# Kernel optimization log

Measured on AMD Instinct MI355X. Metric: run time of the kernel, lower is better.

The kernel has to match this reference:

```python
"""Hybrid bidirectional encoder block (1 layer), parallel head groups (Hymba-style).

Inputs:
  x          (BATCH, SEQ, D_MODEL)          residual stream
  norm_w     (D_MODEL,)                     pre-RMSNorm gain
  w_in       (D_MODEL, IN_WIDTH)            single combined input projection
  q_norm_w   (N_ATTN_HEADS, HEAD_DIM)       per-head query RMSNorm gains
  k_norm_w   (N_ATTN_HEADS, HEAD_DIM)       per-head key RMSNorm gains
  w_fourier  (N_FOURIER_GROUPS, HEAD_DIM, HEAD_DIM) per-group linear map after the 2-D DFT
  w_out      (MIX_WIDTH, D_MODEL)           single output projection
Output:
  y          (BATCH, SEQ, D_MODEL)

Layer: y = x + W_out [ silu(g_f) * Fourier(u_f) ; silu(g_a) * DilatedMix(q,k,v) ]
where (u_f, g_f, q, k, v, g_a) are column partitions of RMSNorm(x) @ W_in.
"""
import jax, jax.numpy as jnp
from jax import lax
import numpy as np

D_MODEL = 1024
BATCH = 8
SEQ = 8192
DEPTH = 1

HEAD_DIM = 64
MIX_WIDTH = D_MODEL
FOURIER_WIDTH = MIX_WIDTH // 2
ATTN_WIDTH = MIX_WIDTH - FOURIER_WIDTH
N_FOURIER_GROUPS = FOURIER_WIDTH // HEAD_DIM
N_SLOTS = ATTN_WIDTH // HEAD_DIM
DILATED_CONFIGS = ((128, 1), (512, 4), (2048, 16))
N_CFG = len(DILATED_CONFIGS)
N_ATTN_HEADS = N_SLOTS * N_CFG
QKV_WIDTH = N_ATTN_HEADS * HEAD_DIM
IN_WIDTH = 2 * FOURIER_WIDTH + 3 * QKV_WIDTH + ATTN_WIDTH
SPLIT_POINTS = tuple(int(p) for p in np.cumsum([FOURIER_WIDTH, FOURIER_WIDTH, QKV_WIDTH, QKV_WIDTH, QKV_WIDTH]))
NORM_EPS = 1e-6
MASK_VALUE = -1e30


def alibi_slopes(n):
    return 2.0 ** (-8.0 * jnp.arange(1, n + 1, dtype=jnp.float32) / n)


def rms_norm(t, w):
    t32 = t.astype(jnp.float32)
    return t32 * lax.rsqrt(jnp.mean(t32 * t32, axis=-1, keepdims=True) + NORM_EPS) * w.astype(jnp.float32)


def dilated_window_attention(q, k, v, window, dilation, slopes):
    """Bidirectional dilated sliding-window attention with ALiBi.

    Query t attends to keys t + j*dilation, |j| <= window / (2*dilation).
    Keys are gathered by stride: the sequence is split into `dilation` residue
    classes; inside each class the pattern is a contiguous band of radius R,
    evaluated with 3 neighbouring key blocks per query block of size R.
    q, k, v: (B, S, H, DH) float32 (q already normed and scaled).
    Returns out (B, S, H, DH) and log softmax denominator lse (B, S, H).
    """
    B, S, H, DH = q.shape
    radius = window // (2 * dilation)
    blk = radius
    L = S // dilation
    N = B * dilation
    nb = -(-L // blk)
    Lp = nb * blk

    def to_sub(t):
        return t.reshape(B, L, dilation, H, DH).transpose(0, 2, 1, 3, 4).reshape(N, L, H, DH)

    qs, ks, vs = to_sub(q), to_sub(k), to_sub(v)
    qb = jnp.pad(qs, ((0, 0), (0, Lp - L), (0, 0), (0, 0))).reshape(N, nb, blk, H, DH)
    pad_kv = ((0, 0), (blk, Lp - L + blk), (0, 0), (0, 0))
    kp = jnp.pad(ks, pad_kv).reshape(N, nb + 2, blk, H, DH)
    vp = jnp.pad(vs, pad_kv).reshape(N, nb + 2, blk, H, DH)
    kb = jnp.concatenate([kp[:, :-2], kp[:, 1:-1], kp[:, 2:]], axis=2)
    vb = jnp.concatenate([vp[:, :-2], vp[:, 1:-1], vp[:, 2:]], axis=2)

    scores = jnp.einsum('nbqhd,nbkhd->nbhqk', qb, kb)
    a = jnp.arange(blk)[:, None]
    c = jnp.arange(3 * blk)[None, :]
    rel = c - blk - a
    key_pos = jnp.arange(nb)[:, None, None] * blk - blk + c[None]
    valid = (jnp.abs(rel)[None] <= radius) & (key_pos >= 0) & (key_pos < L)
    dist = (jnp.abs(rel) * dilation).astype(jnp.float32)
    bias = -slopes[:, None, None] * dist[None]
    scores = jnp.where(valid[None, :, None], scores + bias[None, None], MASK_VALUE)

    m = jnp.max(scores, axis=-1, keepdims=True)
    p = jnp.exp(scores - m)
    s = jnp.sum(p, axis=-1, keepdims=True)
    o = jnp.einsum('nbhqk,nbkhd->nbqhd', p / s, vb)
    lse = (m + jnp.log(s))[..., 0].transpose(0, 1, 3, 2)

    o = o.reshape(N, Lp, H, DH)[:, :L].reshape(B, dilation, L, H, DH).transpose(0, 2, 1, 3, 4).reshape(B, S, H, DH)
    lse = lse.reshape(N, Lp, H)[:, :L].reshape(B, dilation, L, H).transpose(0, 2, 1, 3).reshape(B, S, H)
    return o, lse


def setup_inputs(seed: int = 0) -> dict:
    key = jax.random.key(seed)
    ks = jax.random.split(key, 7)
    x = jax.random.normal(ks[0], (BATCH, SEQ, D_MODEL), jnp.float32)
    norm_w = 1.0 + 0.02 * jax.random.normal(ks[1], (D_MODEL,), jnp.float32)
    w_in = jax.random.normal(ks[2], (D_MODEL, IN_WIDTH), jnp.float32) * D_MODEL ** -0.5
    q_norm_w = 1.0 + 0.02 * jax.random.normal(ks[3], (N_ATTN_HEADS, HEAD_DIM), jnp.float32)
    k_norm_w = 1.0 + 0.02 * jax.random.normal(ks[4], (N_ATTN_HEADS, HEAD_DIM), jnp.float32)
    w_fourier = jax.random.normal(ks[5], (N_FOURIER_GROUPS, HEAD_DIM, HEAD_DIM), jnp.float32) * HEAD_DIM ** -0.5
    w_out = jax.random.normal(ks[6], (MIX_WIDTH, D_MODEL), jnp.float32) * MIX_WIDTH ** -0.5
    return {"x": x, "norm_w": norm_w, "w_in": w_in, "q_norm_w": q_norm_w,
            "k_norm_w": k_norm_w, "w_fourier": w_fourier, "w_out": w_out}


def reference(x, norm_w, w_in, q_norm_w, k_norm_w, w_fourier, w_out):
    B, S, _ = x.shape
    slopes = alibi_slopes(N_SLOTS)
    h = x.astype(jnp.float32)
    for _layer in range(DEPTH):
        hn = rms_norm(h, norm_w)
        proj = hn @ w_in.astype(jnp.float32)
        u_f, g_f, q, k, v, g_a = jnp.split(proj, SPLIT_POINTS, axis=-1)

        u_f = u_f.reshape(B, S, N_FOURIER_GROUPS, HEAD_DIM)
        f = jnp.fft.fft2(u_f, axes=(1, 3), norm="ortho").real.astype(jnp.float32)
        f = jnp.einsum('bsgc,gcd->bsgd', f, w_fourier.astype(jnp.float32)).reshape(B, S, FOURIER_WIDTH)
        y_f = f * jax.nn.silu(g_f)

        q = rms_norm(q.reshape(B, S, N_ATTN_HEADS, HEAD_DIM), q_norm_w) * HEAD_DIM ** -0.5
        k = rms_norm(k.reshape(B, S, N_ATTN_HEADS, HEAD_DIM), k_norm_w)
        v = v.reshape(B, S, N_ATTN_HEADS, HEAD_DIM)
        outs, lses = [], []
        for c, (window, dilation) in enumerate(DILATED_CONFIGS):
            sl = slice(c * N_SLOTS, (c + 1) * N_SLOTS)
            o_c, lse_c = dilated_window_attention(q[:, :, sl], k[:, :, sl], v[:, :, sl], window, dilation, slopes)
            outs.append(o_c)
            lses.append(lse_c)
        alpha = jax.nn.softmax(jnp.stack(lses, axis=0), axis=0)
        o = jnp.sum(alpha[..., None] * jnp.stack(outs, axis=0), axis=0).reshape(B, S, ATTN_WIDTH)
        y_a = o * jax.nn.silu(g_a)

        mixed = jnp.concatenate([y_f, y_a], axis=-1) @ w_out.astype(jnp.float32)
        h = h + mixed
    return h.astype(x.dtype)
```

## Files before the change

kernel.hip:

```cpp
#include <hip/hip_runtime.h>
#include <hip/hip_cooperative_groups.h>
#include <cstdio>
#include <cstdint>
namespace cg = cooperative_groups;
namespace pg8 {
#define PG8_LAS __attribute__((address_space(3)))
typedef unsigned short bf16_t;
typedef short bf16x8 __attribute__((ext_vector_type(8)));
typedef float f32x4 __attribute__((ext_vector_type(4)));
typedef unsigned u32x4 __attribute__((ext_vector_type(4)));
constexpr int BM = 256, BK = 64, HALF = 128, HTB = HALF * BK * 2  , STAGE_BYTES = 8 * HTB, NXCD = 8, WGM = 8;

__host__ __device__ __forceinline__ int lds_byte(int r, int c) { const int st = (r >> 4) * 2 + (c >> 5), rr = r & 15, cc = c & 31, ob = rr * 64 + cc * 2; return st * 1024 + (ob ^ (((ob >> 9) & 1) << 5)); }
__host__ __device__ __forceinline__ void stage_rc(int b, int& R, int& C) { const int st = b / 1024, sb = b % 1024, swz = sb ^ (((sb >> 9) & 1) << 5); R = (st >> 1) * 16 + swz / 64; C = (st & 1) * 32 + (swz % 64) / 2; }
__host__ __device__ __forceinline__ int perm32(int rho) { const int n = rho >> 4, i = rho & 15; return 8 * (i >> 2) + 4 * n + (i & 3); }

struct Unit { int pm, pn; };
struct Gemm { const bf16_t* A; const bf16_t* Bt; int M, N, K; };

struct StaticOrder {
    int nM, nN, nwg, G, c, rep;
    __host__ __device__ void init(int M, int N, int G_, int c_, int rep_ = 1) { nM = M / BM; nN = N / BM; nwg = nM * nN; G = G_; c = c_; rep = rep_; }
    __host__ __device__ bool next(int i, Unit& u) const {
        const int per = (nwg + G - 1) / G; if (i >= per * rep) return false; const long L = (long)(i % per) * G + c; if (L >= nwg) return false;
// ... 60 lines not shown
        PG8_STAGE(PG8_SB(1, 0), cB + kstep, voffB); PG8_STAGE(PG8_SA(1, 0), cA + kstep, voffA); PG8_STAGE(PG8_SB(1, 1), cB + hstepB + kstep, voffB);
        PG8_WAIT_V(6); PG8_BAR;
    }
    for (;;) {
        const bool has_next = S.next(ui + 1, nxt);
        const char* nA = has_next ? (const char*)g.A + (size_t)nxt.pm * tstep : cA; const char* nB = has_next ? (const char*)g.Bt + (size_t)nxt.pn * tstep : cB;
        for (int t = 0; t < nt; t += 2) {
            const bool last = (t == nt - 2);
            const char* a1 = cA + (size_t)(t + 1) * kstep;
            const char* a2 = last ? nA : cA + (size_t)(t + 2) * kstep; const char* b2 = last ? nB : cB + (size_t)(t + 2) * kstep;
            const char* a3 = a2 + kstep; const char* b3 = b2 + kstep;
            if (last && has_next) S.a_ready(nxt);
            if constexpr (SP2) {
            PG8_LDB(B0, 0, 0); PG8_LDB(B1, 0, 1); PG8_SCHED; PG8_LDA(At, 0, 0); PG8_STAGE(PG8_SA(1, 1), a1 + hstep, voffA);
            PG8_WAIT_V(8); PG8_WAIT_L(0); PG8_BAR; PG8_MMA(0, 0, At, B0); PG8_MMA(0, 1, At, B1); PG8_BAR; PG8_SCHED;
            PG8_LDA(At, 0, 1); PG8_STAGE(PG8_SB(0, 0), b2, voffB); PG8_STAGE(PG8_SB(0, 1), b2 + hstepB, voffB); PG8_STAGE(PG8_SA(0, 0), a2, voffA);
            PG8_WAIT_V(8); PG8_WAIT_L(0); PG8_BAR; PG8_MMA(1, 0, At, B0); PG8_MMA(1, 1, At, B1); PG8_BAR; PG8_SCHED;
            PG8_LDB(B0, 1, 0); PG8_LDB(B1, 1, 1); PG8_SCHED; PG8_LDA(At, 1, 0); PG8_STAGE(PG8_SA(0, 1), a2 + hstep, voffA);
            PG8_WAIT_V(8); PG8_WAIT_L(0); PG8_BAR; PG8_MMA(0, 0, At, B0); PG8_MMA(0, 1, At, B1); PG8_BAR; PG8_SCHED;
            PG8_LDA(At, 1, 1); PG8_STAGE(PG8_SB(1, 0), b3, voffB); PG8_STAGE(PG8_SB(1, 1), b3 + hstepB, voffB); PG8_STAGE(PG8_SA(1, 0), a3, voffA);
            PG8_WAIT_V(8); PG8_WAIT_L(0); PG8_BAR; PG8_MMA(1, 0, At, B0); PG8_MMA(1, 1, At, B1); PG8_BAR; PG8_SCHED;
            } else {
            PG8_LDB(B0, 0, 0); PG8_SCHED; PG8_LDA(At, 0, 0); PG8_STAGE(PG8_SA(1, 1), a1 + hstep, voffA);
            PG8_WAIT_L(8); PG8_BAR; PG8_WAIT_L(0); PG8_MMA(0, 0, At, B0); PG8_BAR; PG8_SCHED;
            PG8_LDB(B1, 0, 1); PG8_STAGE(PG8_SB(0, 0), b2, voffB);
            PG8_BAR; PG8_WAIT_L(0); PG8_MMA(0, 1, At, B1); PG8_BAR;
            PG8_LDA(At, 0, 1); PG8_STAGE(PG8_SA(0, 0), a2, voffA);
            PG8_BAR; PG8_WAIT_L(0); PG8_MMA(1, 0, At, B0); PG8_BAR; PG8_SCHED;
            PG8_STAGE(PG8_SB(0, 1), b2 + hstepB, voffB);
            PG8_WAIT_V(6); PG8_BAR; PG8_MMA(1, 1, At, B1); PG8_BAR;
            PG8_LDB(B0, 1, 0); PG8_SCHED; PG8_LDA(At, 1, 0); PG8_STAGE(PG8_SA(0, 1), a2 + hstep, voffA);
            PG8_WAIT_L(8); PG8_BAR; PG8_WAIT_L(0); PG8_MMA(0, 0, At, B0); PG8_BAR; PG8_SCHED;
            PG8_LDB(B1, 1, 1); PG8_STAGE(PG8_SB(1, 0), b3, voffB);
            PG8_BAR; PG8_WAIT_L(0); PG8_MMA(0, 1, At, B1); PG8_BAR;
            PG8_LDA(At, 1, 1); PG8_STAGE(PG8_SA(1, 0), a3, voffA);
            PG8_BAR; PG8_WAIT_L(0); PG8_MMA(1, 0, At, B0); PG8_BAR; PG8_SCHED;
            PG8_STAGE(PG8_SB(1, 1), b3 + hstepB, voffB);
            PG8_WAIT_V(6); PG8_BAR; PG8_MMA(1, 1, At, B1); PG8_BAR;
            }
        }
        if constexpr (ALIGN_EPI) { if (wr == 0) PG8_BAR; }
        if constexpr (!Epi::AFTER_DRAIN) { E(acc, cur, wr, wc, fr, fq); S.done(cur); }
        if (!has_next) break;
#pragma unroll
        for (int a = 0; a < 2; ++a)
#pragma unroll
            for (int b = 0; b < 2; ++b)
#pragma unroll
                for (int m = 0; m < 4; ++m)
#pragma unroll
                    for (int n = 0; n < 2; ++n) acc[a][b][m][n] = (f32x4){0.f, 0.f, 0.f, 0.f};
        cur = nxt; cA = nA; cB = nB; ++ui;
        if constexpr (ALIGN_EPI) { if (wr == 1) PG8_BAR; }
    }
    PG8_WAIT_V(0);
    if constexpr (!ALIGN_EPI) { if (wr == 0) PG8_BAR; }
    PG8_BAR;
    if constexpr (Epi::AFTER_DRAIN) { E.fused(acc, cur, wr, wc, fr, fq, lds, wid, lane); S.done(cur); }
#undef PG8_SA
#undef PG8_SB
#undef PG8_STAGE
#undef PG8_LDA
#undef PG8_LDB
#undef PG8_MMA
#undef PG8_WAIT_V
#undef PG8_WAIT_L
#undef PG8_BAR
#undef PG8_SCHED
}
}
#define LAS __attribute__((address_space(3)))
typedef unsigned short bf16_t;
typedef short bf16x8 __attribute__((ext_vector_type(8)));
typedef short s16x4 __attribute__((ext_vector_type(4)));
typedef short v4i16_t __attribute__((ext_vector_type(4)));
typedef float f32x4 __attribute__((ext_vector_type(4)));
typedef float f32x16 __attribute__((ext_vector_type(16)));
typedef unsigned u32x4 __attribute__((ext_vector_type(4)));
typedef unsigned u32x2 __attribute__((ext_vector_type(2)));

constexpr int SEQ = 8192, DM = 1024, MTOK = 65536, NIN = 6144, QKVW = 1536;
constexpr size_t WS_WT = 0, WS_WOT = 13631488, WS_RS = 15728640, WS_LSE = 15990784, WS_BAR = 23068672, WS_GMT = 24117248, WS_XB = 33554432, WS_Z = 167772160, WS_G = 301989888,
                 WS_Q = 436207616, WS_K = 637534208, WS_V = 838860800, WS_END = 1040187392;
constexpr int LDS_BYTES = 161856;
constexpr float LOG2E = 1.4426950408889634f;

__device__ __forceinline__ unsigned f2bf(float f) { unsigned u = __builtin_bit_cast(unsigned, f); return (u + 0x7fffu + ((u >> 16) & 1u)) >> 16; }
typedef float f32x2_t __attribute__((ext_vector_type(2))); typedef __bf16 bf16x2_t __attribute__((ext_vector_type(2)));
__device__ __forceinline__ unsigned pk2(float lo, float hi) { f32x2_t v = {lo, hi}; bf16x2_t b = __builtin_convertvector(v, bf16x2_t); return __builtin_bit_cast(unsigned, b); }
__device__ __forceinline__ float bflo(unsigned w) { return __builtin_bit_cast(float, w << 16); }
__device__ __forceinline__ float bfhi(unsigned w) { return __builtin_bit_cast(float, w & 0xffff0000u); }
__device__ __forceinline__ int crow(int r, int hi) { return (r & 3) + 8 * (r >> 2) + 4 * hi; }
__device__ __forceinline__ float wave_sum(float v) {
#pragma unroll
    for (int o = 1; o < 64; o <<= 1) v += __shfl_xor(v, o);
    return v;
}
__device__ __forceinline__ s16x4 trrd(LAS const unsigned char* p) { return __builtin_bit_cast(s16x4, __builtin_amdgcn_ds_read_tr16_b64_v4i16((LAS v4i16_t*)p)); }
__device__ __forceinline__ float silu_f(float v) { return v * __builtin_amdgcn_rcpf(1.f + __builtin_amdgcn_exp2f(-v * LOG2E)); }
#define LDS_WAIT() asm volatile("s_waitcnt lgkmcnt(0)" ::: "memory")
template <int CTRL> __device__ __forceinline__ unsigned dpp_mov(unsigned v) { return (unsigned)__builtin_amdgcn_update_dpp(0, (int)v, CTRL, 0xF, 0xF, true); }
template <int CTRL> __device__ __forceinline__ float dpp_movf(float v) { return __builtin_bit_cast(float, dpp_mov<CTRL>(__builtin_bit_cast(unsigned, v))); }

struct Args { const float *x, *norm_w, *w_in, *qw, *kw, *wf, *w_out; float* out; unsigned char* ws; };

__device__ __forceinline__ void transpose_item(const float* W, int ldw, int ncol0, bf16_t* WT, int row_off, const float* kscale, LAS float* scr, int kb, int nb, int lane) {
    const int k0 = 64 * kb, n0 = 32 * nb;
#pragma unroll 8
    for (int i = 0; i < 32; ++i) { const int kk = 2 * i + (lane >> 5); float v = W[(size_t)(k0 + kk) * ldw + ncol0 + n0 + (lane & 31)]; if (kscale) v *= kscale[k0 + kk]; scr[kk * 33 + (lane & 31)] = v; }
    LDS_WAIT();
    const int c = lane & 7;
#pragma unroll
    for (int j = 0; j < 4; ++j) { const int n = (lane >> 3) + 8 * j; const LAS float* s = scr + (8 * c) * 33 + n;
        u32x4 o; o.x = pk2(s[0 * 33], s[1 * 33]); o.y = pk2(s[2 * 33], s[3 * 33]); o.z = pk2(s[4 * 33], s[5 * 33]); o.w = pk2(s[6 * 33], s[7 * 33]);
        *(u32x4*)(WT + (size_t)(row_off + n0 + n) * 1024 + k0 + 8 * c) = o; }
    LDS_WAIT();
}
__device__ __forceinline__ void gmt_unit(const Args& a, LAS unsigned char* lds, int unit, int tid) {
    bf16_t* GmT = (bf16_t*)(a.ws + WS_GMT);
    LAS float* tab = (LAS float*)lds;
    if (tid < 64) { float sn, cs; sincospif((float)tid * (1.f / 32.f), &sn, &cs); tab[2 * tid] = cs; tab[2 * tid + 1] = sn; }
    __syncthreads();
    const int g = unit >> 2, d = 16 * (unit & 3) + (tid >> 5), c32 = tid & 31;
    float acc[4] = {0.f, 0.f, 0.f, 0.f};
    for (int l = 0; l < 64; ++l) { const float w = a.wf[(size_t)(g * 64 + l) * 64 + d];
#pragma unroll
        for (int e = 0; e < 4; ++e) { const int cc = c32 * 4 + e, c = cc & 63, idx = (l * c) & 63; acc[e] += w * (cc < 64 ? tab[2 * idx] : -tab[2 * idx + 1]); } }
#pragma unroll
    for (int e = 0; e < 4; ++e) GmT[(size_t)(g * 64 + d) * 128 + c32 * 4 + e] = (bf16_t)f2bf(acc[e] * 0.125f);
    __syncthreads();
}
__device__ __forceinline__ void phase0(const Args& a, LAS unsigned char* lds, int tid, int lane, int wave) {
    bf16_t* Wt = (bf16_t*)(a.ws + WS_WT); bf16_t* WoT = (bf16_t*)(a.ws + WS_WOT); bf16_t* xb = (bf16_t*)(a.ws + WS_XB);
    const int G = gridDim.x, bx = blockIdx.x;
    for (int u = bx; u < 32; u += G) gmt_unit(a, lds, u, tid);
    if (bx == G - 1 && wave < 3) {
        for (int hd = wave * 8; hd < wave * 8 + 8; ++hd) {
            float gqm = fabsf(a.qw[hd * 64 + lane]), gkm = fabsf(a.kw[hd * 64 + lane]);
#pragma unroll
            for (int o = 1; o < 64; o <<= 1) { gqm = fmaxf(gqm, __shfl_xor(gqm, o)); gkm = fmaxf(gkm, __shfl_xor(gkm, o)); }
            if (lane == 0) ((float*)(a.ws + WS_RS))[hd] = 8.08f * LOG2E * gqm * gkm;
        }
    }
    LAS float* scr = (LAS float*)(lds + 32768 + wave * 8448);
    const int gw = bx * 8 + wave, NGW = G * 8;
    constexpr int I_IN = 16 * 192, I_OUT = 16 * 32;
    for (int it = gw; it < I_IN + I_OUT; it += NGW) {
        if (it < I_IN) transpose_item(a.w_in, 6144, 0, Wt, 0, a.norm_w, scr, it / 192, it % 192, lane);
        else { const int r = it - I_IN; transpose_item(a.w_out, 1024, 0, WoT, 0, nullptr, scr, r / 32, r % 32, lane); }
    }
    for (int row = gw; row < MTOK; row += 2 * NGW) {
        const int row2 = row + NGW; const bool has2 = row2 < MTOK;
        const f32x4* xr = (const f32x4*)(a.x + (size_t)row * DM) + lane; const f32x4* xr2 = (const f32x4*)(a.x + (size_t)(has2 ? row2 : row) * DM) + lane;
        f32x4 v[4], v2[4]; float s = 0.f, s2 = 0.f;
#pragma unroll
        for (int j = 0; j < 4; ++j) { v[j] = __builtin_nontemporal_load(xr + 64 * j); v2[j] = __builtin_nontemporal_load(xr2 + 64 * j); }
#pragma unroll
        for (int j = 0; j < 4; ++j) { s += (v[j].x * v[j].x + v[j].y * v[j].y) + (v[j].z * v[j].z + v[j].w * v[j].w); s2 += (v2[j].x * v2[j].x + v2[j].y * v2[j].y) + (v2[j].z * v2[j].z + v2[j].w * v2[j].w); }
        s = wave_sum(s); s2 = wave_sum(s2);
        const float r = 1.0f / sqrtf(s * (1.f / DM) + 1e-6f), r2 = 1.0f / sqrtf(s2 * (1.f / DM) + 1e-6f);
        u32x2* o = (u32x2*)(xb + (size_t)row * DM) + lane;
#pragma unroll
        for (int j = 0; j < 4; ++j) { u32x2 w; w.x = pk2(v[j].x * r, v[j].y * r); w.y = pk2(v[j].z * r, v[j].w * r); o[64 * j] = w; }
        if (has2) { u32x2* o2 = (u32x2*)(xb + (size_t)row2 * DM) + lane;
#pragma unroll
            for (int j = 0; j < 4; ++j) { u32x2 w; w.x = pk2(v2[j].x * r2, v2[j].y * r2); w.y = pk2(v2[j].z * r2, v2[j].w * r2); o2[64 * j] = w; } }
    }
// ... 119 lines not shown
    const bf16_t* Y = (const bf16_t*)(a.ws + WS_XB); const bf16_t* Gb = (const bf16_t*)(a.ws + WS_G); bf16_t* ym = (bf16_t*)(a.ws + WS_Z); const bf16_t* GmT = (const bf16_t*)(a.ws + WS_GMT);
    const int h = lane >> 5, l31 = lane & 31, ksub = wave >> 2, mh = (wave >> 1) & 1, nt = wave & 1;
    bf16x8 af[2][8];
#pragma unroll
    for (int z = 0; z < 2; ++z) { const int m = 64 * mh + 32 * z + l31, k2 = m & 63, imrow = m >> 6;
#pragma unroll
      for (int ks = 0; ks < 8; ++ks) { unsigned pw[4];
#pragma unroll
        for (int jj = 0; jj < 4; ++jj) { float vv[2];
#pragma unroll
            for (int e = 0; e < 2; ++e) { const int kk = 16 * ks + 8 * h + 2 * jj + e, ri = kk >> 6, s2 = kk & 63; float sn, cs; sincospif((float)((s2 * k2) & 63) * (1.f / 32.f), &sn, &cs);
                vv[e] = (imrow == 0 ? (ri == 0 ? cs : -sn) : (ri == 0 ? sn : cs)) * 0.125f; }
            pw[jj] = pk2(vv[0], vv[1]); }
        u32x4 t; t.x = pw[0]; t.y = pw[1]; t.z = pw[2]; t.w = pw[3]; af[z][ks] = __builtin_bit_cast(bf16x8, t); } }
    const int q = (lane & 15) >> 2, p = lane & 3, blk = (lane >> 4) & 1;
    LAS const unsigned char* rb = lds + (ksub * 128 + 8 * h + q) * TP + 32 * blk + 8 * p + nt * 64;
    LAS unsigned char* tt = lds + 49152;
    LAS float* ot = (LAS float*)(lds + 83968);
    const int mt2 = wave >> 1, nt2 = wave & 1;
    u32x4 ld[4];
#define DFT2_ISSUE(uu) do { const int dc_ = (uu) & 7, k1p_ = ((uu) >> 3) & 63, b_ = (uu) >> 9; \
        if (k1p_ == 0) { _Pragma("unroll") for (int z_ = 0; z_ < 2; ++z_) { const int ci_ = tid + 512 * z_; const size_t o_ = (size_t)(ci_ >> 3) * 512 + dc_ * 64 + (ci_ & 7) * 8; \
                ld[z_] = __builtin_nontemporal_load((const u32x4*)(Y + ((size_t)(b_ * 128) * 128) * 512 + o_)); ld[2 + z_] = __builtin_nontemporal_load((const u32x4*)(Y + ((size_t)(b_ * 128 + 64) * 128) * 512 + o_)); } } \
        else { const bf16_t* src_ = Y + ((size_t)(b_ * 128 + k1p_) * 128 + (tid >> 3)) * 512 + dc_ * 64 + (tid & 7) * 8; ld[0] = __builtin_nontemporal_load((const u32x4*)src_); ld[1] = __builtin_nontemporal_load((const u32x4*)(src_ + (size_t)64 * 512)); } } while (0)
    if ((int)blockIdx.x < 4096) DFT2_ISSUE((int)blockIdx.x);
    for (int u = blockIdx.x; u < 4096; u += gridDim.x) {
        const int dc = u & 7, k1p = (u >> 3) & 63, b = u >> 9;
        bf16x8 gf[8];
#pragma unroll
        for (int ks = 0; ks < 8; ++ks) gf[ks] = *(const bf16x8*)(GmT + (size_t)(dc * 64 + 32 * nt2 + l31) * 128 + 16 * ks + 8 * h);
        const int k1a = k1p, k1b = k1p == 0 ? 64 : 128 - k1p;
        const int tr_e = tid >> 2, qt_e = tid & 3; const size_t tok_e = (size_t)b * SEQ + ((tr_e >> 6) ? k1b : k1a) + 128 * (tr_e & 63);
        const u32x4 g0 = __builtin_nontemporal_load((const u32x4*)(Gb + tok_e * 1024 + dc * 64 + qt_e * 16)), g1 = __builtin_nontemporal_load((const u32x4*)(Gb + tok_e * 1024 + dc * 64 + qt_e * 16 + 8));
        if (k1p == 0) {
#pragma unroll
            for (int z = 0; z < 2; ++z) { const int ci = tid + 512 * z, row = ci >> 3, ch = ci & 7; *(LAS u32x4*)(lds + row * TP + ch * 16) = ld[z]; *(LAS u32x4*)(lds + (128 + row) * TP + ch * 16) = ld[2 + z]; }
        } else {
            const int s2 = tid >> 3, ch = tid & 7;
            const u32x4 yr = ld[0], yi = ld[1];
            float sn, cs; sincospif((float)s2 * (1.f / 32.f), &sn, &cs);
            u32x4 zr, zi;
#pragma unroll
            for (int e = 0; e < 4; ++e) { const float rl = bflo(yr[e]), rh = bfhi(yr[e]), il = bflo(yi[e]), ih = bfhi(yi[e]);
                zr[e] = pk2(rl * cs + il * sn, rh * cs + ih * sn); zi[e] = pk2(rl * sn - il * cs, rh * sn - ih * cs); }
            *(LAS u32x4*)(lds + s2 * TP + ch * 16) = yr; *(LAS u32x4*)(lds + (64 + s2) * TP + ch * 16) = yi;
            *(LAS u32x4*)(lds + (128 + s2) * TP + ch * 16) = zr; *(LAS u32x4*)(lds + (192 + s2) * TP + ch * 16) = zi;
        }
        __syncthreads();
        if (u + (int)gridDim.x < 4096) DFT2_ISSUE(u + (int)gridDim.x);
        f32x16 acc[2]; acc[0] = f32x16{}; acc[1] = f32x16{};
#pragma unroll
        for (int ks = 0; ks < 8; ++ks) { const s16x4 lo = trrd(rb + ks * 16 * TP), hi = trrd(rb + ks * 16 * TP + 4 * TP);
            const bf16x8 bfr = __builtin_shufflevector(lo, hi, 0, 1, 2, 3, 4, 5, 6, 7);
            acc[0] = __builtin_amdgcn_mfma_f32_32x32x16_bf16(af[0][ks], bfr, acc[0], 0, 0, 0);
            acc[1] = __builtin_amdgcn_mfma_f32_32x32x16_bf16(af[1][ks], bfr, acc[1], 0, 0, 0); }
#pragma unroll
        for (int z = 0; z < 2; ++z)
#pragma unroll
            for (int i = 0; i < 16; ++i) *(LAS bf16_t*)(tt + (ksub * 64 + 32 * z + crow(i, h)) * TTP + (mh * 64 + 32 * nt + l31) * 2) = (bf16_t)f2bf(acc[z][i]);
        __syncthreads();
        f32x16 o2 = f32x16{};
#pragma unroll
        for (int ks = 0; ks < 8; ++ks) { const bf16x8 tf = *(LAS const bf16x8*)(tt + (32 * mt2 + l31) * TTP + (16 * ks + 8 * h) * 2);
            o2 = __builtin_amdgcn_mfma_f32_32x32x16_bf16(tf, gf[ks], o2, 0, 0, 0); }
#pragma unroll
        for (int i = 0; i < 16; ++i) ot[(32 * mt2 + crow(i, h)) * 64 + 32 * nt2 + l31] = o2[i];
        __syncthreads();
        {
            const int tr = tid >> 2, qt = tid & 3, ks2 = tr >> 6, k2 = tr & 63;
            const size_t tok = (size_t)b * SEQ + (ks2 ? k1b : k1a) + 128 * k2;
            const LAS f32x4* op = (const LAS f32x4*)(ot + tr * 64 + qt * 16);
            const f32x4 v0 = op[0], v1 = op[1], v2 = op[2], v3 = op[3];
            u32x4 w0, w1;
            w0.x = pk2(v0.x * bflo(g0.x), v0.y * bfhi(g0.x)); w0.y = pk2(v0.z * bflo(g0.y), v0.w * bfhi(g0.y)); w0.z = pk2(v1.x * bflo(g0.z), v1.y * bfhi(g0.z)); w0.w = pk2(v1.z * bflo(g0.w), v1.w * bfhi(g0.w));
            w1.x = pk2(v2.x * bflo(g1.x), v2.y * bfhi(g1.x)); w1.y = pk2(v2.z * bflo(g1.y), v2.w * bfhi(g1.y)); w1.z = pk2(v3.x * bflo(g1.z), v3.y * bfhi(g1.z)); w1.w = pk2(v3.z * bflo(g1.w), v3.w * bfhi(g1.w));
            *(u32x4*)(ym + tok * 1024 + dc * 64 + qt * 16) = w0; *(u32x4*)(ym + tok * 1024 + dc * 64 + qt * 16 + 8) = w1;
        }
        __syncthreads();
    }
}

constexpr int KP = 144, VP = 192, KROWS = 384, LDS_VOFF = KROWS * KP;
struct AUnit { int b, hd, dil, L, r, i0; };
__device__ __forceinline__ AUnit attn_decode(int n) {
    AUnit w; const int quarter = 3 - n / 1536, m = n % 1536, sub = m & 7; w.hd = (m >> 3) % 24; w.b = m / 192;
    const int cfg = w.hd >> 3;
    const int blk32 = cfg == 0 ? quarter * 8 + sub : (cfg == 1 ? (sub >> 1) * 8 + quarter * 2 + (sub & 1) : (((quarter & 1) * 8 + sub) * 2 + (quarter >> 1)));
    const int dsh = 2 * cfg, nbr = 32 >> dsh; w.dil = 1 << dsh; w.L = SEQ >> dsh; w.r = blk32 / nbr; w.i0 = (blk32 % nbr) * 256; return w;
}
__device__ __forceinline__ void attn_issue(const AUnit& w, const bf16_t* Qb, const bf16_t* Kb, const bf16_t* Vb, int tid, int wave, int lane, u32x4 (&kv)[6], u32x4 (&vv)[6]) {
    const int ch = tid & 7;
#pragma unroll
    for (int i = 0; i < 6; ++i) { const int row = (tid + 512 * i) >> 3; int pk = w.i0 - 64 + row; pk = pk < 0 ? 0 : (pk >= w.L ? w.L - 1 : pk);
        const size_t off = ((size_t)(w.b * 24 + w.hd) * SEQ + (size_t)(w.r * w.L + pk)) * 64 + ch * 8; kv[i] = *(const u32x4*)(Kb + off); vv[i] = *(const u32x4*)(Vb + off); }
}
__device__ __forceinline__ float attn_tile_exp(f32x16& st, int j, float tlf, float bsl, float rlo, float rhi) {
    float sum = 0.f;
#pragma unroll
    for (int i = 0; i < 16; ++i) { const float tmp = (float)(32 * j - 64 + (i & 3) + 8 * (i >> 2)) + tlf;
        float arg = __builtin_fmaf(-bsl, __builtin_fabsf(tmp), st[i]);
        arg = (tmp >= rlo && tmp <= rhi) ? arg : -1.0e30f;
        const float pe = __builtin_amdgcn_exp2f(arg); st[i] = pe; sum += pe; }
    return sum;
}
__device__ __forceinline__ void attn_phase(const Args& a, LAS unsigned char* lds, int tid, int lane, int wave) {
    asm volatile("" : "+v"(tid), "+v"(lane));
    bf16_t* Qb = (bf16_t*)(a.ws + WS_Q); const bf16_t* Kb = (const bf16_t*)(a.ws + WS_K); const bf16_t* Vb = (const bf16_t*)(a.ws + WS_V); float* LSE = (float*)(a.ws + WS_LSE);
    const int h = lane >> 5, l31 = lane & 31;
    const int q = (lane & 15) >> 2, p = lane & 3, blk = (lane >> 4) & 1;
    int u = blockIdx.x;
    u32x4 kv[6], vv[6];
    if (u < 6144) { const AUnit w0 = attn_decode(u); attn_issue(w0, Qb, Kb, Vb, tid, wave, lane, kv, vv); }
    while (u < 6144) {
        const AUnit w = attn_decode(u);
        const int hd = w.hd, slot = hd & 7, L = w.L, i0 = w.i0;
        const int iq = i0 + 32 * wave + l31; const size_t tq = (size_t)w.b * SEQ + (size_t)iq * w.dil + w.r;
        bf16_t* qrow = Qb + ((size_t)(w.b * 24 + hd) * SEQ + (size_t)(w.r * L + iq)) * 64;
        u32x4 qv[4];
#pragma unroll
        for (int ks = 0; ks < 4; ++ks) qv[ks] = *(const u32x4*)(qrow + 16 * ks + 8 * h);
        {
            const int ch = tid & 7;
            const f32x4 g0 = *(const f32x4*)(a.kw + hd * 64 + ch * 8), g1 = *(const f32x4*)(a.kw + hd * 64 + ch * 8 + 4);
#pragma unroll
            for (int i = 0; i < 6; ++i) { const int row = (tid + 512 * i) >> 3;
                const float e0 = bflo(kv[i].x), e1 = bfhi(kv[i].x), e2 = bflo(kv[i].y), e3 = bfhi(kv[i].y), e4 = bflo(kv[i].z), e5 = bfhi(kv[i].z), e6 = bflo(kv[i].w), e7 = bfhi(kv[i].w);
                float ss = (e0 * e0 + e1 * e1) + (e2 * e2 + e3 * e3) + (e4 * e4 + e5 * e5) + (e6 * e6 + e7 * e7);
                ss += dpp_movf<0xB1>(ss); ss += dpp_movf<0x4E>(ss); ss += dpp_movf<0x141>(ss);
                const float rk = __builtin_amdgcn_rsqf(ss * (1.f / 64.f) + 1e-6f);
                u32x4 wv; wv.x = pk2(e0 * rk * g0.x, e1 * rk * g0.y); wv.y = pk2(e2 * rk * g0.z, e3 * rk * g0.w); wv.z = pk2(e4 * rk * g1.x, e5 * rk * g1.y); wv.w = pk2(e6 * rk * g1.z, e7 * rk * g1.w);
                *(LAS u32x4*)(lds + row * KP + ch * 16) = wv;
                *(LAS u32x4*)(lds + LDS_VOFF + row * VP + ch * 16) = vv[i];
                if (i & 1) __builtin_amdgcn_sched_barrier(0); }
        }
        bf16x8 qf[4];
        {
            float ss = 0.f;
#pragma unroll
            for (int ks = 0; ks < 4; ++ks)
#pragma unroll
                for (int e = 0; e < 4; ++e) { const float lo = bflo(qv[ks][e]), hi = bfhi(qv[ks][e]); ss += lo * lo + hi * hi; }
            ss += __shfl_xor(ss, 32);
            const float rq = 0.125f * LOG2E * __builtin_amdgcn_rsqf(ss * (1.f / 64.f) + 1e-6f);
#pragma unroll
            for (int ks = 0; ks < 4; ++ks) { const f32x4 g0 = *(const f32x4*)(a.qw + hd * 64 + 16 * ks + 8 * h), g1 = *(const f32x4*)(a.qw + hd * 64 + 16 * ks + 8 * h + 4); u32x4 wv;
                wv.x = pk2(bflo(qv[ks].x) * rq * g0.x, bfhi(qv[ks].x) * rq * g0.y); wv.y = pk2(bflo(qv[ks].y) * rq * g0.z, bfhi(qv[ks].y) * rq * g0.w);
                wv.z = pk2(bflo(qv[ks].z) * rq * g1.x, bfhi(qv[ks].z) * rq * g1.y); wv.w = pk2(bflo(qv[ks].w) * rq * g1.z, bfhi(qv[ks].w) * rq * g1.w);
                qf[ks] = __builtin_bit_cast(bf16x8, wv); }
        }
        const float mb = ((const float*)(a.ws + WS_RS))[hd];
        __syncthreads();
        const int un = u + gridDim.x;
        if (un < 6144) { const AUnit wn = attn_decode(un); attn_issue(wn, Qb, Kb, Vb, tid, wave, lane, kv, vv); }
        const float bsl = __builtin_amdgcn_exp2f(-(float)(slot + 1)) * (float)w.dil * LOG2E;
        int tl = 4 * h - l31; asm volatile("" : "+v"(tl));
        const float tlf = (float)tl;
        const int lo_i = -iq > -64 ? -iq : -64, hi_i = (L - 1 - iq) < 64 ? (L - 1 - iq) : 64;
        const float rlo = (float)lo_i, rhi = (float)hi_i;
        const int wq0 = i0 + 32 * wave;
        const bool edge = (wq0 < 64) || (wq0 + 32 > L - 64);
        float sum = 0.f;
        f32x16 o[2]; o[0] = f32x16{}; o[1] = f32x16{};
#pragma unroll
        for (int j = 0; j < 5; ++j) {
            f32x16 st;
#pragma unroll
            for (int i = 0; i < 16; ++i) st[i] = -mb;
            LAS const unsigned char* kp = lds + (32 * wave + 32 * j + l31) * KP + 16 * h;
#pragma unroll
            for (int ks = 0; ks < 4; ++ks) { const bf16x8 kf = *(LAS const bf16x8*)(kp + 32 * ks); st = __builtin_amdgcn_mfma_f32_32x32x16_bf16(kf, qf[ks], st, 0, 0, 0); }
            sum += attn_tile_exp(st, j, tlf, bsl, rlo, rhi);
#pragma unroll
            for (int s2 = 0; s2 < 2; ++s2) { u32x4 pw; pw.x = pk2(st[8 * s2 + 0], st[8 * s2 + 1]); pw.y = pk2(st[8 * s2 + 2], st[8 * s2 + 3]); pw.z = pk2(st[8 * s2 + 4], st[8 * s2 + 5]); pw.w = pk2(st[8 * s2 + 6], st[8 * s2 + 7]);
                const bf16x8 pf = __builtin_bit_cast(bf16x8, pw);
                LAS const unsigned char* vp = lds + LDS_VOFF + (32 * wave + 32 * j + 16 * s2 + 4 * h + q) * VP + 32 * blk + 8 * p;
#pragma unroll
                for (int dt = 0; dt < 2; ++dt) { const s16x4 lo = trrd(vp + dt * 64), hi = trrd(vp + 8 * VP + dt * 64);
                    const bf16x8 vf = __builtin_shufflevector(lo, hi, 0, 1, 2, 3, 4, 5, 6, 7);
                    o[dt] = __builtin_amdgcn_mfma_f32_32x32x16_bf16(vf, pf, o[dt], 0, 0, 0); } }
            __builtin_amdgcn_sched_barrier(0);
        }
        sum += __shfl_xor(sum, 32);
        const float inv = __builtin_amdgcn_rcpf(sum);
        {
            LAS unsigned char* ost = lds + 129024 + wave * 4096;
#pragma unroll
            for (int dt = 0; dt < 2; ++dt)
#pragma unroll
                for (int ig = 0; ig < 4; ++ig) { u32x2 wv; wv.x = pk2(o[dt][4 * ig] * inv, o[dt][4 * ig + 1] * inv); wv.y = pk2(o[dt][4 * ig + 2] * inv, o[dt][4 * ig + 3] * inv);
                    const int p8 = 8 * dt + 2 * ig + h; *(LAS u32x2*)(ost + l31 * 128 + 8 * (p8 ^ (l31 & 15))) = wv; }
            asm volatile("s_waitcnt lgkmcnt(0)" ::: "memory");
            bf16_t* obase = qrow - l31 * 64;
#pragma unroll
            for (int it = 0; it < 4; ++it) { const int r = 8 * it + (lane >> 3), c16 = lane & 7;
                u32x4 v = *(LAS const u32x4*)(ost + r * 128 + 16 * (c16 ^ ((r & 15) >> 1)));
                if (r & 1) { const unsigned t0 = v.x, t1 = v.y; v.x = v.z; v.y = v.w; v.z = t0; v.w = t1; }
                *(u32x4*)(obase + (size_t)r * 64 + c16 * 8) = v; asm volatile("" ::: "memory"); }
        }
        if (h == 0) LSE[tq * 24 + hd] = mb + __builtin_amdgcn_logf(sum);
        __syncthreads();
        u = un;
    }
}
__device__ __forceinline__ void merge_phase(const Args& a, int lane, int wave) {
    asm volatile("" : "+v"(lane));
    const bf16_t* Ob = (const bf16_t*)(a.ws + WS_Q); const bf16_t* Gb = (const bf16_t*)(a.ws + WS_G); const float* LSE = (const float*)(a.ws + WS_LSE); bf16_t* ym = (bf16_t*)(a.ws + WS_Z);
    const int gw = blockIdx.x * 8 + wave, NGW = gridDim.x * 8, slot = lane >> 3;
    for (int tok0 = gw; tok0 < MTOK; tok0 += 2 * NGW) {
        u32x4 o0[2], o1[2], o2[2], g[2]; float l0[2], l1[2], l2[2];
#pragma unroll
        for (int z = 0; z < 2; ++z) { int tok = tok0 + z * NGW; tok = tok < MTOK ? tok : tok0;
            l0[z] = LSE[(size_t)tok * 24 + slot]; l1[z] = LSE[(size_t)tok * 24 + 8 + slot]; l2[z] = LSE[(size_t)tok * 24 + 16 + slot];
            const int b = tok >> 13, t = tok & (SEQ - 1), part = lane & 7;
            o0[z] = __builtin_nontemporal_load((const u32x4*)(Ob + ((size_t)(b * 24 + slot) * SEQ + t) * 64 + part * 8));
            o1[z] = __builtin_nontemporal_load((const u32x4*)(Ob + ((size_t)(b * 24 + 8 + slot) * SEQ + (t & 3) * 2048 + (t >> 2)) * 64 + part * 8));
            o2[z] = __builtin_nontemporal_load((const u32x4*)(Ob + ((size_t)(b * 24 + 16 + slot) * SEQ + (t & 15) * 512 + (t >> 4)) * 64 + part * 8));
            g[z] = __builtin_nontemporal_load((const u32x4*)(Gb + (size_t)tok * 1024 + 512 + lane * 8)); }
#pragma unroll
        for (int z = 0; z < 2; ++z) { const int tok = tok0 + z * NGW; if (tok >= MTOK) break;
            const float mx = fmaxf(l0[z], fmaxf(l1[z], l2[z]));
            float w0 = __builtin_amdgcn_exp2f(l0[z] - mx), w1 = __builtin_amdgcn_exp2f(l1[z] - mx), w2 = __builtin_amdgcn_exp2f(l2[z] - mx);
            const float inv = 1.0f / (w0 + w1 + w2); w0 *= inv; w1 *= inv; w2 *= inv;
            u32x4 w;
#pragma unroll
            for (int e = 0; e < 4; ++e) { const float lo = (bflo(o0[z][e]) * w0 + bflo(o1[z][e]) * w1 + bflo(o2[z][e]) * w2) * bflo(g[z][e]); const float hi = (bfhi(o0[z][e]) * w0 + bfhi(o1[z][e]) * w1 + bfhi(o2[z][e]) * w2) * bfhi(g[z][e]); w[e] = pk2(lo, hi); }
            *(u32x4*)(ym + (size_t)tok * 1024 + 512 + lane * 8) = w; }
    }
}

#define XB_TMO      128
#define XB_XCNT(j)  (256  + 64 * (j))
#define XB_XSUB(j)  (1280 + 64 * (j))
#define XB_XGEN(j)  (2304 + 64 * (j))
#define XB_TOP      3328
#define XB_TOPGEN   3392
#define XCD_BAR_WORDS 3456
#define XB_SPIN_CAP (1u << 18)

__device__ __forceinline__ unsigned xb_ld(unsigned* p)              { return __hip_atomic_load(p, __ATOMIC_RELAXED, __HIP_MEMORY_SCOPE_AGENT); }
__device__ __forceinline__ unsigned xb_add(unsigned* p, unsigned v) { return __hip_atomic_fetch_add(p, v, __ATOMIC_RELAXED, __HIP_MEMORY_SCOPE_AGENT); }
__device__ __forceinline__ unsigned xb_xcc_id() { return (unsigned)__builtin_amdgcn_s_getreg((3 << 11) | 20) & 0xFu; }
#define XB_SPIN(cond, bar) do { unsigned _sp = 0; while (cond) { __builtin_amdgcn_s_sleep(1); \
    if ((++_sp & 255u) == 0u) { if (xb_ld(&(bar)[XB_TMO])) break; if (_sp > XB_SPIN_CAP) { atomicAdd(&(bar)[XB_TMO], 1u); break; } } } } while (0)

struct XcdBarrier {
    unsigned* bar; unsigned x;
    volatile LAS unsigned* st;
};

__device__ __forceinline__ XcdBarrier xcd_barrier_post(unsigned* bar, volatile LAS unsigned* st) {
    XcdBarrier b; b.bar = bar; b.x = xb_xcc_id(); b.st = st;
    if (threadIdx.x == 0) (void)xb_add(&bar[XB_XCNT(b.x)], 1u);
    return b;
}
__device__ __forceinline__ void xcd_barrier_complete(unsigned* bar, unsigned x, unsigned& nloc, unsigned& nx) {
    const unsigned G = gridDim.x * gridDim.y * gridDim.z;
    unsigned sum, cnt, mine, sp = 0u;
    for (;;) {
        sum = 0u; cnt = 0u; mine = 0u;
#pragma unroll
        for (unsigned j = 0; j < 16; ++j) { const unsigned c = xb_ld(&bar[XB_XCNT(j)]); sum += c; cnt += (c > 0u) ? 1u : 0u; mine = (j == x) ? c : mine; }
        if (sum == G) break;
        __builtin_amdgcn_s_sleep(1);
        if ((++sp & 255u) == 0u) { if (xb_ld(&bar[XB_TMO])) break; if (sp > XB_SPIN_CAP) { atomicAdd(&bar[XB_TMO], 1u); break; } }
    }
    nloc = mine > 0u ? mine : 1u; nx = cnt > 0u ? cnt : 1u;
}

__device__ __forceinline__ void xcd_barrier(const XcdBarrier& b) {
    asm volatile("s_waitcnt vmcnt(0)" ::: "memory");
    __syncthreads();
    if (threadIdx.x == 0) {
        unsigned* bar = b.bar;
        __builtin_amdgcn_s_waitcnt(0);
        unsigned nloc = b.st[0], nx = b.st[1];
        if (nloc == 0u) { xcd_barrier_complete(bar, b.x, nloc, nx); b.st[0] = nloc; b.st[1] = nx; }
        const unsigned old = xb_add(&bar[XB_XSUB(b.x)], 1u);
        const unsigned gen = old / nloc;
        if (old + 1u == (gen + 1u) * nloc) {
            __builtin_amdgcn_fence(__ATOMIC_RELEASE, "agent");
            asm volatile("s_waitcnt vmcnt(0)" ::: "memory");
            const unsigned og = xb_add(&bar[XB_TOP], 1u);
            const unsigned tg = og / nx;
            if (og + 1u == (tg + 1u) * nx) xb_add(&bar[XB_TOPGEN], 1u);
            else XB_SPIN(xb_ld(&bar[XB_TOPGEN]) == tg, bar);
            __builtin_amdgcn_fence(__ATOMIC_ACQUIRE, "agent");
            xb_add(&bar[XB_XGEN(b.x)], 1u);
            asm volatile("s_waitcnt vmcnt(0)" ::: "memory");
        } else {
            XB_SPIN(xb_ld(&bar[XB_XGEN(b.x)]) == gen, bar);
            __builtin_amdgcn_fence(__ATOMIC_ACQUIRE, "agent");
            asm volatile("s_waitcnt vmcnt(0)" ::: "memory");
        }
    }
    __syncthreads();
}

__global__ void __launch_bounds__(512, 2) mega_fwd(Args a) {
    extern __shared__ __attribute__((aligned(16))) unsigned char lds_raw[];
    LAS unsigned char* lds = (LAS unsigned char*)lds_raw;
    cg::grid_group grid = cg::this_grid();
    const int tid = threadIdx.x, lane = tid & 63, wave = __builtin_amdgcn_readfirstlane(tid >> 6);
    volatile LAS unsigned* bst = (volatile LAS unsigned*)(lds + 161792);
    if (tid < 2) bst[tid] = 0u;
    __syncthreads();
    XcdBarrier bar = xcd_barrier_post((unsigned*)(a.ws + WS_BAR), bst);
    if (a.ws == nullptr) grid.sync();
#ifndef REP0
#define REP0 1
#define REP1 1
#define REPD1 1
#define REPD2 1
#define REPM 1
#define REP4 1
#endif
    for (int rep = 0; rep < REP0; ++rep) phase0(a, lds, tid, lane, wave);
    xcd_barrier(bar);
    {
        pg8::Gemm g{(const pg8::bf16_t*)(a.ws + WS_XB), (const pg8::bf16_t*)(a.ws + WS_WT), MTOK, NIN, DM}; pg8::StaticOrder S; S.init(MTOK, NIN, gridDim.x, (int)blockIdx.x, REP1);
        Epi1 E{(bf16_t*)(a.ws + WS_Z), (bf16_t*)(a.ws + WS_G), (bf16_t*)(a.ws + WS_Q), (bf16_t*)(a.ws + WS_K), (bf16_t*)(a.ws + WS_V)};
        pg8::gemm_phase<Epi1, pg8::StaticOrder, true, true>(lds, g, S, E);
    }
    xcd_barrier(bar);
    attn_phase(a, lds, tid, lane, wave);
    for (int rep = 0; rep < REPD1; ++rep) dft1_phase(a, lds, tid, lane, wave);
    xcd_barrier(bar);
    for (int rep = 0; rep < REPM; ++rep) merge_phase(a, lane, wave);
    for (int rep = 0; rep < REPD2; ++rep) dft2_phase(a, lds, tid, lane, wave);
    xcd_barrier(bar);
    {
        pg8::Gemm g{(const pg8::bf16_t*)(a.ws + WS_Z), (const pg8::bf16_t*)(a.ws + WS_WOT), MTOK, DM, DM}; pg8::StaticOrder S; S.init(MTOK, DM, gridDim.x, (int)blockIdx.x, REP4);
        Epi2 E{a.x, a.out};
        pg8::gemm_phase<Epi2, pg8::StaticOrder, true, true>(lds, g, S, E);
    }
}

extern "C" void kernel_launch(void* const* d_in, const int* in_sizes, int n_in, void* d_out, int out_size, void* d_ws, size_t ws_size, hipStream_t stream) {
    static int grid = 0;
    if (grid == 0) {
        if (n_in != 7 || in_sizes[0] != MTOK * DM || out_size != MTOK * DM || ws_size < WS_END) { fprintf(stderr, "kernel_launch: unexpected shapes / workspace (%d inputs, ws %zu)\n", n_in, ws_size); grid = -1; return; }
        int dev = 0, cus = 0, per_cu = 0;
        hipGetDevice(&dev); hipDeviceGetAttribute(&cus, hipDeviceAttributeMultiprocessorCount, dev);
        hipFuncSetAttribute((const void*)mega_fwd, hipFuncAttributeMaxDynamicSharedMemorySize, LDS_BYTES);
        hipOccupancyMaxActiveBlocksPerMultiprocessor(&per_cu, (const void*)mega_fwd, 512, LDS_BYTES);
        if (per_cu < 1) { fprintf(stderr, "kernel_launch: occupancy query says %d blocks per CU\n", per_cu); per_cu = 1; }
        grid = cus;
        (void)hipGetLastError();
    }
    if (grid < 0) return;
    Args a{};
    a.x = (const float*)d_in[0]; a.norm_w = (const float*)d_in[1]; a.w_in = (const float*)d_in[2]; a.qw = (const float*)d_in[3]; a.kw = (const float*)d_in[4];
    a.wf = (const float*)d_in[5]; a.w_out = (const float*)d_in[6]; a.out = (float*)d_out; a.ws = (unsigned char*)d_ws;
    if (hipMemsetAsync((char*)d_ws + WS_BAR, 0, 16384, stream) != hipSuccess) { fprintf(stderr, "kernel_launch: memset of the barrier words failed\n"); return; }
    void* args[] = {&a};
    hipError_t e = hipLaunchCooperativeKernel((const void*)mega_fwd, dim3(grid), dim3(512), args, LDS_BYTES, stream);
    if (e != hipSuccess) fprintf(stderr, "cooperative launch failed: %s (grid %d)\n", hipGetErrorString(e), grid);
}
```

Before: 1.379 ms.

## Fuse cfg-0 attention with three-way LSE merge and gate, prefetch Q rows

Splits the attention phase in two: the dilated configs (dil 4 and 16) run before the barrier, and the dense cfg-0 heads run after it, where each block merges its fresh output with the stored dilated outputs using LSE-softmax weights, applies the gate and writes the mixed activations directly. This removes the separate merge phase and the store/reload of cfg-0 outputs and LSEs through global memory. It also prefetches the next unit's Q rows early to overlap their latency. The cost is an unbalanced split of attention work across two phases (the fused half does extra loads per row), and slightly more LDS.

Result: no change. 1.377 ms (-0.2%).

```diff
diff --git a/kernel.hip b/kernel.hip
--- a/kernel.hip
+++ b/kernel.hip
@@ -166,7 +166,7 @@
 constexpr int SEQ = 8192, DM = 1024, MTOK = 65536, NIN = 6144, QKVW = 1536;
 constexpr size_t WS_WT = 0, WS_WOT = 13631488, WS_RS = 15728640, WS_LSE = 15990784, WS_BAR = 23068672, WS_GMT = 24117248, WS_XB = 33554432, WS_Z = 167772160, WS_G = 301989888,
                  WS_Q = 436207616, WS_K = 637534208, WS_V = 838860800, WS_END = 1040187392;
-constexpr int LDS_BYTES = 161856;
+constexpr int LDS_BYTES = 162944;
 constexpr float LOG2E = 1.4426950408889634f;
 
 __device__ __forceinline__ unsigned f2bf(float f) { unsigned u = __builtin_bit_cast(unsigned, f); return (u + 0x7fffu + ((u >> 16) & 1u)) >> 16; }
@@ -452,11 +452,9 @@
 
 constexpr int KP = 144, VP = 192, KROWS = 384, LDS_VOFF = KROWS * KP;
 struct AUnit { int b, hd, dil, L, r, i0; };
-__device__ __forceinline__ AUnit attn_decode(int n) {
-    AUnit w; const int quarter = 3 - n / 1536, m = n % 1536, sub = m & 7; w.hd = (m >> 3) % 24; w.b = m / 192;
-    const int cfg = w.hd >> 3;
-    const int blk32 = cfg == 0 ? quarter * 8 + sub : (cfg == 1 ? (sub >> 1) * 8 + quarter * 2 + (sub & 1) : (((quarter & 1) * 8 + sub) * 2 + (quarter >> 1)));
-    const int dsh = 2 * cfg, nbr = 32 >> dsh; w.dil = 1 << dsh; w.L = SEQ >> dsh; w.r = blk32 / nbr; w.i0 = (blk32 % nbr) * 256; return w;
+__device__ __forceinline__ AUnit attn_decode(int u, int hd0, int nh) {
+    AUnit w; const int blk32 = u & 31; w.hd = hd0 + (u >> 5) % nh; w.b = u / (32 * nh);
+    const int dsh = 2 * (w.hd >> 3), nbr = 32 >> dsh; w.dil = 1 << dsh; w.L = SEQ >> dsh; w.r = blk32 / nbr; w.i0 = (blk32 % nbr) * 256; return w;
 }
 __device__ __forceinline__ void attn_issue(const AUnit& w, const bf16_t* Qb, const bf16_t* Kb, const bf16_t* Vb, int tid, int wave, int lane, u32x4 (&kv)[6], u32x4 (&vv)[6]) {
     const int ch = tid & 7;
@@ -473,22 +471,22 @@
         const float pe = __builtin_amdgcn_exp2f(arg); st[i] = pe; sum += pe; }
     return sum;
 }
-__device__ __forceinline__ void attn_phase(const Args& a, LAS unsigned char* lds, int tid, int lane, int wave) {
+template <bool FUSED> __device__ __forceinline__ void attn_phase(const Args& a, LAS unsigned char* lds, int tid, int lane, int wave) {
+    constexpr int HD0 = FUSED ? 0 : 8, NH = FUSED ? 8 : 16, NU = 8 * NH * 32;
     asm volatile("" : "+v"(tid), "+v"(lane));
     bf16_t* Qb = (bf16_t*)(a.ws + WS_Q); const bf16_t* Kb = (const bf16_t*)(a.ws + WS_K); const bf16_t* Vb = (const bf16_t*)(a.ws + WS_V); float* LSE = (float*)(a.ws + WS_LSE);
     const int h = lane >> 5, l31 = lane & 31;
     const int q = (lane & 15) >> 2, p = lane & 3, blk = (lane >> 4) & 1;
     int u = blockIdx.x;
-    u32x4 kv[6], vv[6];
-    if (u < 6144) { const AUnit w0 = attn_decode(u); attn_issue(w0, Qb, Kb, Vb, tid, wave, lane, kv, vv); }
-    while (u < 6144) {
-        const AUnit w = attn_decode(u);
+    u32x4 kv[6], vv[6], qv[4];
+#define ATTN_QLOAD(W) do { const bf16_t* qr_ = Qb + ((size_t)((W).b * 24 + (W).hd) * SEQ + (size_t)((W).r * (W).L + (W).i0 + 32 * wave + l31)) * 64; \
+        _Pragma("unroll") for (int ks_ = 0; ks_ < 4; ++ks_) qv[ks_] = *(const u32x4*)(qr_ + 16 * ks_ + 8 * h); } while (0)
+    if (u < NU) { const AUnit w0 = attn_decode(u, HD0, NH); attn_issue(w0, Qb, Kb, Vb, tid, wave, lane, kv, vv); ATTN_QLOAD(w0); }
+    while (u < NU) {
+        const AUnit w = attn_decode(u, HD0, NH);
         const int hd = w.hd, slot = hd & 7, L = w.L, i0 = w.i0;
         const int iq = i0 + 32 * wave + l31; const size_t tq = (size_t)w.b * SEQ + (size_t)iq * w.dil + w.r;
         bf16_t* qrow = Qb + ((size_t)(w.b * 24 + hd) * SEQ + (size_t)(w.r * L + iq)) * 64;
-        u32x4 qv[4];
-#pragma unroll
-        for (int ks = 0; ks < 4; ++ks) qv[ks] = *(const u32x4*)(qrow + 16 * ks + 8 * h);
         {
             const int ch = tid & 7;
             const f32x4 g0 = *(const f32x4*)(a.kw + hd * 64 + ch * 8), g1 = *(const f32x4*)(a.kw + hd * 64 + ch * 8 + 4);
@@ -521,7 +519,7 @@
         const float mb = ((const float*)(a.ws + WS_RS))[hd];
         __syncthreads();
         const int un = u + gridDim.x;
-        if (un < 6144) { const AUnit wn = attn_decode(un); attn_issue(wn, Qb, Kb, Vb, tid, wave, lane, kv, vv); }
+        if (un < NU) { const AUnit wn = attn_decode(un, HD0, NH); attn_issue(wn, Qb, Kb, Vb, tid, wave, lane, kv, vv); }
         const float bsl = __builtin_amdgcn_exp2f(-(float)(slot + 1)) * (float)w.dil * LOG2E;
         int tl = 4 * h - l31; asm volatile("" : "+v"(tl));
         const float tlf = (float)tl;
@@ -551,6 +549,7 @@
             __builtin_amdgcn_sched_barrier(0);
         }
         sum += __shfl_xor(sum, 32);
+        if (un < NU) { const AUnit wq = attn_decode(un, HD0, NH); ATTN_QLOAD(wq); }
         const float inv = __builtin_amdgcn_rcpf(sum);
         {
             LAS unsigned char* ost = lds + 129024 + wave * 4096;
@@ -559,15 +558,36 @@
 #pragma unroll
                 for (int ig = 0; ig < 4; ++ig) { u32x2 wv; wv.x = pk2(o[dt][4 * ig] * inv, o[dt][4 * ig + 1] * inv); wv.y = pk2(o[dt][4 * ig + 2] * inv, o[dt][4 * ig + 3] * inv);
                     const int p8 = 8 * dt + 2 * ig + h; *(LAS u32x2*)(ost + l31 * 128 + 8 * (p8 ^ (l31 & 15))) = wv; }
+            if constexpr (FUSED) { if (h == 0) ((LAS float*)(lds + 161808))[wave * 32 + l31] = mb + __builtin_amdgcn_logf(sum); }
             asm volatile("s_waitcnt lgkmcnt(0)" ::: "memory");
-            bf16_t* obase = qrow - l31 * 64;
-#pragma unroll
-            for (int it = 0; it < 4; ++it) { const int r = 8 * it + (lane >> 3), c16 = lane & 7;
-                u32x4 v = *(LAS const u32x4*)(ost + r * 128 + 16 * (c16 ^ ((r & 15) >> 1)));
-                if (r & 1) { const unsigned t0 = v.x, t1 = v.y; v.x = v.z; v.y = v.w; v.z = t0; v.w = t1; }
-                *(u32x4*)(obase + (size_t)r * 64 + c16 * 8) = v; asm volatile("" ::: "memory"); }
-        }
-        if (h == 0) LSE[tq * 24 + hd] = mb + __builtin_amdgcn_logf(sum);
+            if constexpr (!FUSED) {
+                bf16_t* obase = qrow - l31 * 64;
+#pragma unroll
+                for (int it = 0; it < 4; ++it) { const int r = 8 * it + (lane >> 3), c16 = lane & 7;
+                    u32x4 v = *(LAS const u32x4*)(ost + r * 128 + 16 * (c16 ^ ((r & 15) >> 1)));
+                    if (r & 1) { const unsigned t0 = v.x, t1 = v.y; v.x = v.z; v.y = v.w; v.z = t0; v.w = t1; }
+                    *(u32x4*)(obase + (size_t)r * 64 + c16 * 8) = v; asm volatile("" ::: "memory"); }
+            } else {
+                const bf16_t* Gb = (const bf16_t*)(a.ws + WS_G); bf16_t* ym = (bf16_t*)(a.ws + WS_Z);
+#pragma unroll
+                for (int it = 0; it < 4; ++it) { const int r = 8 * it + (lane >> 3), c16 = lane & 7;
+                    u32x4 v = *(LAS const u32x4*)(ost + r * 128 + 16 * (c16 ^ ((r & 15) >> 1)));
+                    if (r & 1) { const unsigned t0 = v.x, t1 = v.y; v.x = v.z; v.y = v.w; v.z = t0; v.w = t1; }
+                    const int t = i0 + 32 * wave + r; const size_t tokg = (size_t)w.b * SEQ + t;
+                    const float l0 = ((LAS const float*)(lds + 161808))[wave * 32 + r], l1 = LSE[tokg * 24 + 8 + slot], l2 = LSE[tokg * 24 + 16 + slot];
+                    const u32x4 o1 = __builtin_nontemporal_load((const u32x4*)(Qb + ((size_t)(w.b * 24 + 8 + slot) * SEQ + (t & 3) * 2048 + (t >> 2)) * 64 + c16 * 8));
+                    const u32x4 o2 = __builtin_nontemporal_load((const u32x4*)(Qb + ((size_t)(w.b * 24 + 16 + slot) * SEQ + (t & 15) * 512 + (t >> 4)) * 64 + c16 * 8));
+                    const u32x4 g = __builtin_nontemporal_load((const u32x4*)(Gb + tokg * 1024 + 512 + slot * 64 + c16 * 8));
+                    const float mxl = fmaxf(l0, fmaxf(l1, l2));
+                    float w0 = __builtin_amdgcn_exp2f(l0 - mxl), w1 = __builtin_amdgcn_exp2f(l1 - mxl), w2 = __builtin_amdgcn_exp2f(l2 - mxl);
+                    const float iw = 1.0f / (w0 + w1 + w2); w0 *= iw; w1 *= iw; w2 *= iw;
+                    u32x4 ov;
+#pragma unroll
+                    for (int e = 0; e < 4; ++e) { const float lo = (bflo(v[e]) * w0 + bflo(o1[e]) * w1 + bflo(o2[e]) * w2) * bflo(g[e]); const float hi = (bfhi(v[e]) * w0 + bfhi(o1[e]) * w1 + bfhi(o2[e]) * w2) * bfhi(g[e]); ov[e] = pk2(lo, hi); }
+                    *(u32x4*)(ym + tokg * 1024 + 512 + slot * 64 + c16 * 8) = ov; asm volatile("" ::: "memory"); }
+            }
+        }
+        if constexpr (!FUSED) { if (h == 0) LSE[tq * 24 + hd] = mb + __builtin_amdgcn_logf(sum); }
         __syncthreads();
         u = un;
     }
@@ -692,10 +712,10 @@
         pg8::gemm_phase<Epi1, pg8::StaticOrder, true, true>(lds, g, S, E);
     }
     xcd_barrier(bar);
-    attn_phase(a, lds, tid, lane, wave);
+    attn_phase<false>(a, lds, tid, lane, wave);
     for (int rep = 0; rep < REPD1; ++rep) dft1_phase(a, lds, tid, lane, wave);
     xcd_barrier(bar);
-    for (int rep = 0; rep < REPM; ++rep) merge_phase(a, lane, wave);
+    attn_phase<true>(a, lds, tid, lane, wave);
     for (int rep = 0; rep < REPD2; ++rep) dft2_phase(a, lds, tid, lane, wave);
     xcd_barrier(bar);
     {
```
